# Kernel tuning notes

Measured on AMD Instinct MI355X. Metric: run time of the kernel, lower is better.

Reference implementation:

```python
import jax, jax.numpy as jnp
from jax import lax

D_MODEL = 1024
BATCH = 8
SEQ = 2048
DEPTH = 2
DEC_BATCH = 128
DEC_SEQ = 4
PAST_LEN = 16384

W_MIX = 512
N_BRANCH = 4
RG_BLOCKS = 8
RG_BLOCK = W_MIX // RG_BLOCKS
RG_CONV = 4
RG_C = 8.0
CONF_CONV = 31
POOL_WINDOWS = (2, 4, 8, 16)
POOL_GROUPS = len(POOL_WINDOWS)
POOL_GW = W_MIX // POOL_GROUPS
POOL_BUF = max(POOL_WINDOWS) - 1
SC_CONV = 3
D_FF = -(-8 * D_MODEL // (3 * 256)) * 256
IN_COLS = 8 * W_MIX + N_BRANCH * D_MODEL
ALPHA = (2 * DEPTH) ** 0.25
BETA = (8 * DEPTH) ** -0.25
LN_EPS = 1e-5


def layer_norm(x, g, b):
    xf = x.astype(jnp.float32)
    mu = jnp.mean(xf, axis=-1, keepdims=True)
    var = jnp.mean(jnp.square(xf - mu), axis=-1, keepdims=True)
    y = (xf - mu) * lax.rsqrt(var + LN_EPS) * g.astype(jnp.float32) + b.astype(jnp.float32)
    return y.astype(x.dtype)


def causal_dwconv(buf, x, w):
    xp = jnp.concatenate([buf.astype(x.dtype), x], axis=1)
    y = lax.conv_general_dilated(xp, w[:, None, :].astype(x.dtype), window_strides=(1,), padding="VALID",
                                 dimension_numbers=("NWC", "WIO", "NWC"), feature_group_count=x.shape[-1])
    return y, xp[:, -(w.shape[0] - 1):]


def rg_lru(x, h0, w_a, b_a, w_x, b_x, lam):
    bsz, t = x.shape[0], x.shape[1]
    xb = x.reshape(bsz, t, RG_BLOCKS, RG_BLOCK)
    r = jax.nn.sigmoid(jnp.einsum('btnc,ncd->btnd', xb, w_a).reshape(bsz, t, W_MIX) + b_a)
    i = jax.nn.sigmoid(jnp.einsum('btnc,ncd->btnd', xb, w_x).reshape(bsz, t, W_MIX) + b_x)
    log_a = -RG_C * r.astype(jnp.float32) * jax.nn.softplus(-lam.astype(jnp.float32))
    a = jnp.exp(log_a)
    mult = jnp.sqrt(-jnp.expm1(2.0 * log_a))
    b = mult * (i * x).astype(jnp.float32)
    b = b.at[:, 0].add(a[:, 0] * h0.astype(jnp.float32))

    def combine(left, right):
        return (left[0] * right[0], right[0] * left[1] + right[1])

    _, h = lax.associative_scan(combine, (a, b), axis=1)
    return h.astype(x.dtype), h[:, -1].astype(x.dtype)


def pool_mixer(buf, c, start, pool_w, pool_scale):
    bsz, t = c.shape[0], c.shape[1]
    p = jnp.concatenate([buf.astype(c.dtype), c], axis=1).astype(jnp.float32)
    cs = jnp.concatenate([jnp.zeros_like(p[:, :1]), jnp.cumsum(p, axis=1)], axis=1)
    pos = start + jnp.arange(t)
    outs = []
    for g, w in enumerate(POOL_WINDOWS):
        sl = slice(g * POOL_GW, (g + 1) * POOL_GW)
        hi = cs[:, POOL_BUF + 1:POOL_BUF + 1 + t, sl]
        lo = cs[:, POOL_BUF + 1 - w:POOL_BUF + 1 - w + t, sl]
        cnt = jnp.minimum(w, pos + 1).astype(jnp.float32)[None, :, None]
        outs.append((hi - lo) / cnt - p[:, POOL_BUF:, sl])
    m = jnp.concatenate(outs, axis=-1).astype(c.dtype).reshape(bsz, t, POOL_GROUPS, POOL_GW)
    y = jnp.einsum('btgc,gcd->btgd', m, pool_w).reshape(bsz, t, W_MIX) * pool_scale
    return y, p[:, -POOL_BUF:].astype(c.dtype)


def run_layer(x, h0, rg_buf, cf_buf, pool_buf, sc_buf, start,
              w_in, rg_conv_w, rg_conv_b, rg_w_a, rg_b_a, rg_w_x, rg_b_x, rg_lambda,
              cf_conv_w, cf_conv_b, cf_ln_g, cf_ln_b, pool_w, pool_scale, sc_conv_w,
              w_branch, w_out, ln1_g, ln1_b, w_ff_gate, w_ff_up, w_ff_down, ln2_g, ln2_b):
    z = x @ w_in
    a_x, a_gate, b_val, b_gate, c_in, d_b, d_c, d_h, gates = jnp.split(
        z, [W_MIX * k for k in range(1, 9)], axis=-1)
    a_conv, rg_buf_new = causal_dwconv(rg_buf, a_x, rg_conv_w)
    a_h, h_new = rg_lru(a_conv + rg_conv_b, h0, rg_w_a, rg_b_a, rg_w_x, rg_b_x, rg_lambda)
    y_a = a_h * jax.nn.gelu(a_gate)
    glu = b_val * jax.nn.sigmoid(b_gate)
    b_conv, cf_buf_new = causal_dwconv(cf_buf, glu, cf_conv_w)
    y_b = jax.nn.silu(layer_norm(b_conv + cf_conv_b, cf_ln_g, cf_ln_b))
    y_c, pool_buf_new = pool_mixer(pool_buf, c_in, start, pool_w, pool_scale)
    sc_conv, sc_buf_new = causal_dwconv(sc_buf, d_c * d_h, sc_conv_w)
    y_d = d_b * sc_conv
    gate_parts = jnp.split(gates, N_BRANCH, axis=-1)
    branches = (y_a, y_b, y_c, y_d)
    merged = jax.nn.sigmoid(gate_parts[0]) * (branches[0] @ w_branch[0])
    for n in range(1, N_BRANCH):
        merged = merged + jax.nn.sigmoid(gate_parts[n]) * (branches[n] @ w_branch[n])
    x = layer_norm(ALPHA * x + merged @ w_out, ln1_g, ln1_b)
    f = (jax.nn.silu(x @ w_ff_gate) * (x @ w_ff_up)) @ w_ff_down
    x = layer_norm(ALPHA * x + f, ln2_g, ln2_b)
    return x, h_new, rg_buf_new, cf_buf_new, pool_buf_new, sc_buf_new


def setup_inputs(seed: int = 0) -> dict:
    key = jax.random.key(seed)
    ks = iter(jax.random.split(key, 40))
    nrm = lambda shape, s: jax.random.normal(next(ks), shape, jnp.float32) * s
    u = jax.random.uniform(next(ks), (DEPTH, W_MIX), jnp.float32, 0.9, 0.999)
    a_base = u ** (1.0 / RG_C)
    rg_lambda = jnp.log(a_base) - jnp.log1p(-a_base)
    return {
        "x_prompt": nrm((BATCH, SEQ, D_MODEL), 1.0),
        "x_sample": nrm((DEC_BATCH, DEC_SEQ, D_MODEL), 1.0),
        "state_rglru_h": nrm((DEPTH, DEC_BATCH, W_MIX), 0.5),
        "state_rglru_conv": nrm((DEPTH, DEC_BATCH, RG_CONV - 1, W_MIX), 1.0),
        "state_conformer_conv": nrm((DEPTH, DEC_BATCH, CONF_CONV - 1, W_MIX), 0.5),
        "state_pool": nrm((DEPTH, DEC_BATCH, POOL_BUF, W_MIX), 1.0),
        "state_shortconv": nrm((DEPTH, DEC_BATCH, SC_CONV - 1, W_MIX), 1.0),
        "w_in": nrm((DEPTH, D_MODEL, IN_COLS), D_MODEL ** -0.5),
        "rg_conv_w": nrm((DEPTH, RG_CONV, W_MIX), RG_CONV ** -0.5),
        "rg_conv_b": nrm((DEPTH, W_MIX), 0.01),
        "rg_w_a": nrm((DEPTH, RG_BLOCKS, RG_BLOCK, RG_BLOCK), RG_BLOCK ** -0.5),
        "rg_b_a": nrm((DEPTH, W_MIX), 0.01),
        "rg_w_x": nrm((DEPTH, RG_BLOCKS, RG_BLOCK, RG_BLOCK), RG_BLOCK ** -0.5),
        "rg_b_x": nrm((DEPTH, W_MIX), 0.01),
        "rg_lambda": rg_lambda,
        "cf_conv_w": nrm((DEPTH, CONF_CONV, W_MIX), CONF_CONV ** -0.5),
        "cf_conv_b": nrm((DEPTH, W_MIX), 0.01),
        "cf_ln_g": 1.0 + nrm((DEPTH, W_MIX), 0.02),
        "cf_ln_b": nrm((DEPTH, W_MIX), 0.02),
        "pool_w": nrm((DEPTH, POOL_GROUPS, POOL_GW, POOL_GW), POOL_GW ** -0.5),
        "pool_scale": 1.0 + nrm((DEPTH, W_MIX), 0.1),
        "sc_conv_w": nrm((DEPTH, SC_CONV, W_MIX), SC_CONV ** -0.5),
        "w_branch": nrm((DEPTH, N_BRANCH, W_MIX, D_MODEL), BETA * W_MIX ** -0.5),
        "w_out": nrm((DEPTH, D_MODEL, D_MODEL), BETA * D_MODEL ** -0.5),
        "ln1_g": 1.0 + nrm((DEPTH, D_MODEL), 0.02),
        "ln1_b": nrm((DEPTH, D_MODEL), 0.02),
        "w_ff_gate": nrm((DEPTH, D_MODEL, D_FF), D_MODEL ** -0.5),
        "w_ff_up": nrm((DEPTH, D_MODEL, D_FF), D_MODEL ** -0.5),
        "w_ff_down": nrm((DEPTH, D_FF, D_MODEL), BETA * D_FF ** -0.5),
        "ln2_g": 1.0 + nrm((DEPTH, D_MODEL), 0.02),
        "ln2_b": nrm((DEPTH, D_MODEL), 0.02),
    }


def reference(x_prompt, x_sample, state_rglru_h, state_rglru_conv, state_conformer_conv, state_pool,
              state_shortconv, w_in, rg_conv_w, rg_conv_b, rg_w_a, rg_b_a, rg_w_x, rg_b_x, rg_lambda,
              cf_conv_w, cf_conv_b, cf_ln_g, cf_ln_b, pool_w, pool_scale, sc_conv_w, w_branch, w_out,
              ln1_g, ln1_b, w_ff_gate, w_ff_up, w_ff_down, ln2_g, ln2_b):
    weights = (w_in, rg_conv_w, rg_conv_b, rg_w_a, rg_b_a, rg_w_x, rg_b_x, rg_lambda,
               cf_conv_w, cf_conv_b, cf_ln_g, cf_ln_b, pool_w, pool_scale, sc_conv_w,
               w_branch, w_out, ln1_g, ln1_b, w_ff_gate, w_ff_up, w_ff_down, ln2_g, ln2_b)
    bp = x_prompt.shape[0]
    dt = x_prompt.dtype
    yp, ys = x_prompt, x_sample
    p_new = [[] for _ in range(5)]
    s_new = [[] for _ in range(5)]
    for l in range(DEPTH):
        wl = [w[l] for w in weights]
        zero_states = (jnp.zeros((bp, W_MIX), dt),
                       jnp.zeros((bp, RG_CONV - 1, W_MIX), dt),
                       jnp.zeros((bp, CONF_CONV - 1, W_MIX), dt),
                       jnp.zeros((bp, POOL_BUF, W_MIX), dt),
                       jnp.zeros((bp, SC_CONV - 1, W_MIX), dt))
        outp = run_layer(yp, *zero_states, 0, *wl)
        outs = run_layer(ys, state_rglru_h[l], state_rglru_conv[l], state_conformer_conv[l],
                         state_pool[l], state_shortconv[l], PAST_LEN, *wl)
        yp, ys = outp[0], outs[0]
        for k in range(5):
            p_new[k].append(outp[k + 1])
            s_new[k].append(outs[k + 1])
    p_h, p_rgc, p_cf, p_pool, p_sc = [jnp.stack(v, axis=0) for v in p_new]
    s_h, s_rgc, s_cf, s_pool, s_sc = [jnp.stack(v, axis=0) for v in s_new]
    return (yp, ys, p_h, p_rgc, p_cf, p_pool, p_sc, s_h, s_rgc, s_cf, s_pool, s_sc)
```

## Files before the change

### kernel.hip

```cpp
#include <hip/hip_runtime.h>
#include <cstdio>
#include <cstdint>

#ifndef PROBE_REP
#define PROBE_REP 0
#endif
#define NREP(k) (1 + ((PROBE_REP >> (k)) & 1))
#ifndef PROBE2
#define PROBE2 0
#endif
#define NREP2(j) (1 + ((PROBE2 >> (j)) & 1))
#ifndef MK_SPLIT
#define MK_SPLIT 0
#endif

constexpr int DM = 1024, WMIX = 512, NPB = 8, SEQ = 2048, NSB = 128, DSEQ = 4;
constexpr int MP = NPB * SEQ, MS = NSB * DSEQ, M = MP + MS;
constexpr int FF = 2816, INC = 8192, ZC = 3072, YC = 2048, GC = 4096;
constexpr float LN_EPS = 1e-5f, ALPHA = 1.41421356237f;
constexpr size_t O_Y = 0, O_PH = (size_t)M * DM, O_PRGC = O_PH + 8192, O_PCF = O_PRGC + 24576, O_PPOOL = O_PCF + 245760, O_PSC = O_PPOOL + 122880,
                 O_SH = O_PSC + 16384, O_SRGC = O_SH + 131072, O_SCF = O_SRGC + 393216, O_SPOOL = O_SCF + 3932160, O_SSC = O_SPOOL + 1966080, O_END = O_SSC + 262144;
static_assert(O_END == 24403968, "output map");

__device__ __forceinline__ int opqv(int v) { asm volatile("" : "+v"(v)); return v; }
__device__ __forceinline__ int lane_now() { int l; asm volatile("v_mbcnt_lo_u32_b32 %0, -1, 0\n\tv_mbcnt_hi_u32_b32 %0, -1, %0" : "=v"(l)); return l; }
__device__ __forceinline__ int opqs(int v) { asm volatile("" : "+s"(v)); return v; }
namespace pg8 {
#define PG8_LAS __attribute__((address_space(3)))
typedef unsigned short bf16_t;
typedef short bf16x8 __attribute__((ext_vector_type(8)));
typedef float f32x4 __attribute__((ext_vector_type(4)));
typedef float f32x2 __attribute__((ext_vector_type(2)));
typedef unsigned u32x4 __attribute__((ext_vector_type(4)));
typedef unsigned u32x2 __attribute__((ext_vector_type(2)));
typedef _Float16 f16x4 __attribute__((ext_vector_type(4)));
typedef _Float16 f16x8 __attribute__((ext_vector_type(8)));
constexpr int BM = 256, BK = 64, HALF = 128, HTB = HALF * BK * 2, STAGE_BYTES = 8 * HTB, NXCD = 8, WGM = 8;

__host__ __device__ __forceinline__ int lds_byte(int r, int c) { const int st = (r >> 4) * 2 + (c >> 5), rr = r & 15, cc = c & 31, ob = rr * 64 + cc * 2; return st * 1024 + (ob ^ (((ob >> 9) & 1) << 5)); }
__host__ __device__ __forceinline__ void stage_rc(int b, int& R, int& C) { const int st = b / 1024, sb = b % 1024, swz = sb ^ (((sb >> 9) & 1) << 5); R = (st >> 1) * 16 + swz / 64; C = (st & 1) * 32 + (swz % 64) / 2; }
__host__ __device__ __forceinline__ int perm32(int rho) { const int n = rho >> 4, i = rho & 15; return 8 * (i >> 2) + 4 * n + (i & 3); }

struct Unit { int pm, pn, nt, mode, aux; long offA, offB; };
struct Gemm { const bf16_t* A; const bf16_t* Bt; int lda, ldb; };

enum { SK_PLAIN = 0, SK_P3 = 1, SK_P4 = 2, SK_P6 = 3 };
struct UnitOrder {
    int kind, nN, nwgP, nS, ntP, G, c; long offA_s;
    __device__ __forceinline__ void init(int kind_, int N_, int K_, int G_, int c_, long offA_s_, bool prompt = true, bool sample = true) { kind = kind_; nN = N_ / BM; nwgP = prompt ? 64 * nN : 0; ntP = K_ / BK; G = G_; c = c_; offA_s = offA_s_;
        nS = !sample ? 0 : kind_ == SK_PLAIN ? 2 * nN : kind_ == SK_P3 ? 32 : kind_ == SK_P4 ? 128 : 88; }
    __device__ __forceinline__ bool next(int i, Unit& u, const Gemm& g) const {
        const long L = (long)i * G + c; const long ra = (long)BM * g.lda * 2, rb = (long)BM * g.ldb * 2;
        if (L < nwgP) {
            int wgid = (int)L; { const int q = nwgP / NXCD, xcd = wgid % NXCD, off = wgid / NXCD; wgid = xcd * q + off; }
            const int nig = WGM * nN; u.pm = (wgid / nig) * WGM + ((wgid % nig) % WGM); u.pn = (wgid % nig) / WGM;
            u.nt = ntP; u.mode = 0; u.aux = 0; u.offA = u.pm * ra; u.offB = u.pn * rb; return true; }
        const int s = (int)(L - nwgP); if (s >= nS) return false;
        if (kind == SK_PLAIN) { u.pm = 64 + (s & 1); u.pn = s >> 1; u.nt = ntP; u.mode = 0; u.aux = 0; u.offA = u.pm * ra; u.offB = u.pn * rb; }
        else if (kind == SK_P3) { const int n = s & 3, tile = s >> 2; u.pm = 64 + (tile & 1); u.pn = tile >> 1; u.nt = 8; u.mode = 1; u.aux = n; u.offA = u.pm * ra + 1024 * n; u.offB = u.pn * rb + 1024 * n; }
        else if (kind == SK_P4) { const int ch = s & 15, tile = s >> 4, n = ch >> 2, kin = (ch & 3) * 256; u.pm = 64 + (tile & 1); u.pn = tile >> 1; u.nt = 4; u.mode = 1; u.aux = ch;
            u.offA = offA_s + ((long)(n * 512 + (u.pm - 64) * 256) * 1024 + kin) * 2; u.offB = u.pn * rb + kin * 2; }
        else { const int ch = s % 11, tile = s / 11; u.pm = 64 + (tile & 1); u.pn = tile >> 1; u.nt = 4; u.mode = 1; u.aux = ch; u.offA = u.pm * ra + 512 * ch; u.offB = u.pn * rb + 512 * ch; }
        return true;
    }
};

__device__ __forceinline__ unsigned cvt_pk_bf16(float lo, float hi) { unsigned r; asm volatile("v_cvt_pk_bf16_f32 %0, %1, %2" : "=v"(r) : "v"(lo), "v"(hi)); return r; }
__device__ __forceinline__ float sigmoidf_fast(float x) { return __builtin_amdgcn_rcpf(1.0f + __builtin_amdgcn_exp2f(-1.44269504089f * x)); }
__device__ __forceinline__ float gelu_tanh(float x) { const float t = x * x, y = x * fmaf(t, -0.10294324f, -2.3022082f); return x * __builtin_amdgcn_rcpf(1.0f + __builtin_amdgcn_exp2f(y)); }

__device__ __forceinline__ void acc_zero(f32x4 (&acc)[2][2][4][2]) {
#pragma unroll
    for (int a = 0; a < 2; ++a)
#pragma unroll
        for (int b = 0; b < 2; ++b)
#pragma unroll
            for (int m = 0; m < 4; ++m)
#pragma unroll
                for (int n = 0; n < 2; ++n) acc[a][b][m][n] = (f32x4){0.f, 0.f, 0.f, 0.f};
}
__device__ __forceinline__ float* state_ptr(float* out, int R, int keep, int layer, size_t p_off, size_t s_off) {
    if (R < MP) { const int b = R >> 11, j = (R & 2047) - (2048 - keep); return j < 0 ? nullptr : out + p_off + (size_t)((layer * 8 + b) * keep + j) * 512; }
    const int s = (R - MP) >> 2, j = (R & 3) + keep - 4; return j < 0 ? nullptr : out + s_off + (size_t)((layer * 128 + s) * keep + j) * 512;
}

struct EpiMix {
    static constexpr bool PERM = true, MIDK = false;
    __device__ __forceinline__ void init(f32x4 (&acc)[2][2][4][2], const Unit&, int, int) const { acc_zero(acc); }
    bf16_t* Z; float* out; int layer;
    __device__ __forceinline__ void midk(f32x4 (&)[2][2][4][2], const Unit&, int, int, int, int, int) const {}
    __device__ __forceinline__ void operator()(f32x4 (&acc)[2][2][4][2], const Unit& u, int wr, int wc, int fr_, int fq_) const {
        const int lane_ = lane_now(), fr = lane_ & 15, fq = lane_ >> 4; (void)fr_; (void)fq_;
        const int pn = u.pn; int type, zcol, keep = 0, scol = 0; size_t poff = 0, soff = 0;
        if (pn < 2) { type = 0; zcol = 256 * pn; keep = 3; scol = zcol; poff = O_PRGC; soff = O_SRGC; }
        else if (pn < 4) { type = 1; zcol = 512 + 256 * (pn - 2); }
        else if (pn < 8) { type = 2; zcol = 1024 + 128 * (pn - 4); keep = 30; scol = 128 * (pn - 4); poff = O_PCF; soff = O_SCF; }
// ... 222 lines not shown
    const int aoff = lds_byte(wr * 64 + fr, fq * 8), boff = lds_byte(wc * 32 + fr, fq * 8);
#define PG8_SA(b, h) (((b) * 2 + (h)) * HTB)
#define PG8_SB(b, h) ((4 + (b) * 2 + (h)) * HTB)
#define PG8_STAGE(bufoff, gbase, voff) do { _Pragma("unroll") for (int _i = 0; _i < 2; ++_i) \
        __builtin_amdgcn_global_load_lds((const unsigned*)((const char*)(gbase) + (voff)[_i]), (PG8_LAS unsigned*)(lds + (bufoff) + ldsw + _i * 8192), 16, 0, 0); } while (0)
#define PG8_LDA(dst, b, h) do { _Pragma("unroll") for (int m = 0; m < 4; ++m) _Pragma("unroll") for (int k = 0; k < 2; ++k) dst[m][k] = *(const PG8_LAS bf16x8*)(lds + PG8_SA(b, h) + aoff + m * 2048 + k * 1024); } while (0)
#define PG8_LDB(dst, b, h) do { _Pragma("unroll") for (int n = 0; n < 2; ++n) _Pragma("unroll") for (int k = 0; k < 2; ++k) dst[n][k] = *(const PG8_LAS bf16x8*)(lds + PG8_SB(b, h) + boff + n * 2048 + k * 1024); } while (0)
#define PG8_MMA(ai, bj, At, Bt) do { __builtin_amdgcn_s_setprio(1); _Pragma("unroll") for (int m = 0; m < 4; ++m) _Pragma("unroll") for (int n = 0; n < 2; ++n) _Pragma("unroll") for (int k = 0; k < 2; ++k) \
        acc[ai][bj][m][n] = __builtin_amdgcn_mfma_f32_16x16x32_bf16(Bt[n][k], At[m][k], acc[ai][bj][m][n], 0, 0, 0); __builtin_amdgcn_s_setprio(0); } while (0)
#define PG8_WAIT_V(n) asm volatile("s_waitcnt vmcnt(" #n ")" ::: "memory")
#define PG8_WAIT_L(n) asm volatile("s_waitcnt lgkmcnt(" #n ")" ::: "memory")
#define PG8_BAR __builtin_amdgcn_s_barrier()
#define PG8_SCHED __builtin_amdgcn_sched_barrier(0)
    Unit cur, nxt; int ui = 0;
    if (!S.next(0, cur, g)) return;
    f32x4 acc[2][2][4][2];
    E.init(acc, cur, wr, wc);
    bf16x8 At[4][2], B0[2][2], B1[2][2];
    const char* cA = (const char*)g.A + cur.offA; const char* cB = (const char*)g.Bt + cur.offB;
    PG8_STAGE(PG8_SB(0, 0), cB, voffB); PG8_STAGE(PG8_SB(0, 1), cB + hstepB, voffB); PG8_STAGE(PG8_SA(0, 0), cA, voffA); PG8_STAGE(PG8_SA(0, 1), cA + hstepA, voffA);
    if (wr == 1) PG8_BAR;
    PG8_WAIT_V(2); PG8_BAR;
    PG8_STAGE(PG8_SB(1, 0), cB + kstep, voffB); PG8_STAGE(PG8_SA(1, 0), cA + kstep, voffA); PG8_STAGE(PG8_SB(1, 1), cB + hstepB + kstep, voffB);
    PG8_WAIT_V(6); PG8_BAR;
    for (;;) {
        const bool has_next = S.next(ui + 1, nxt, g);
        const char* nA = has_next ? (const char*)g.A + nxt.offA : cA; const char* nB = has_next ? (const char*)g.Bt + nxt.offB : cB;
        const int nt = cur.nt, TSEG = Epi::MIDK ? 8 : nt;
        for (int t0 = 0; t0 < nt; t0 += TSEG) {
        if constexpr (Epi::MIDK) { if (t0 != 0) { PG8_SCHED; E.midk(acc, cur, t0 / TSEG - 1, wr, wc, 0, 0); PG8_SCHED; } }
#pragma unroll 1
        for (int t = t0; t < t0 + TSEG; t += 2) {
            const bool last = (t == nt - 2);
            const char* a1 = cA + (size_t)(t + 1) * kstep;
            const char* a2 = last ? nA : cA + (size_t)(t + 2) * kstep; const char* b2 = last ? nB : cB + (size_t)(t + 2) * kstep;
            const char* a3 = a2 + kstep; const char* b3 = b2 + kstep;
            PG8_LDB(B0, 0, 0); PG8_LDB(B1, 0, 1); PG8_SCHED; PG8_LDA(At, 0, 0); PG8_STAGE(PG8_SA(1, 1), a1 + hstepA, voffA);
            PG8_WAIT_V(8); PG8_WAIT_L(0); PG8_BAR; PG8_MMA(0, 0, At, B0); PG8_MMA(0, 1, At, B1); PG8_BAR; PG8_SCHED;
            PG8_LDA(At, 0, 1); PG8_STAGE(PG8_SB(0, 0), b2, voffB); PG8_STAGE(PG8_SB(0, 1), b2 + hstepB, voffB); PG8_STAGE(PG8_SA(0, 0), a2, voffA);
            PG8_WAIT_V(8); PG8_WAIT_L(0); PG8_BAR; PG8_MMA(1, 0, At, B0); PG8_MMA(1, 1, At, B1); PG8_BAR; PG8_SCHED;
            PG8_LDB(B0, 1, 0); PG8_LDB(B1, 1, 1); PG8_SCHED; PG8_LDA(At, 1, 0); PG8_STAGE(PG8_SA(0, 1), a2 + hstepA, voffA);
            PG8_WAIT_V(8); PG8_WAIT_L(0); PG8_BAR; PG8_MMA(0, 0, At, B0); PG8_MMA(0, 1, At, B1); PG8_BAR; PG8_SCHED;
            PG8_LDA(At, 1, 1); PG8_STAGE(PG8_SB(1, 0), b3, voffB); PG8_STAGE(PG8_SB(1, 1), b3 + hstepB, voffB); PG8_STAGE(PG8_SA(1, 0), a3, voffA);
            PG8_WAIT_V(8); PG8_WAIT_L(0); PG8_BAR; PG8_MMA(1, 0, At, B0); PG8_MMA(1, 1, At, B1); PG8_BAR; PG8_SCHED;
        }
        }
        if constexpr (ALIGN_EPI) { if (wr == 0) PG8_BAR; }
        E(acc, cur, wr, wc, 0, 0);
        if (!has_next) break;
        cur = nxt; cA = nA; cB = nB; ++ui;
        E.init(acc, cur, wr, wc);
        if constexpr (ALIGN_EPI) { if (wr == 1) PG8_BAR; }
    }
    PG8_WAIT_V(0);
    if constexpr (!ALIGN_EPI) { if (wr == 0) PG8_BAR; }
    PG8_BAR;
#undef PG8_SA
#undef PG8_SB
#undef PG8_STAGE
#undef PG8_LDA
#undef PG8_LDB
#undef PG8_MMA
#undef PG8_WAIT_V
#undef PG8_WAIT_L
#undef PG8_BAR
#undef PG8_SCHED
}
}

constexpr int NWAVES = 8;
constexpr int NPHASE = 19;
constexpr size_t MiB = 1u << 20;
constexpr size_t WS_CTL = 0, CTL_ZERO_BYTES = 1 * MiB;
constexpr size_t WS_WA = 1 * MiB;
constexpr size_t WS_XB = 18 * MiB;
constexpr size_t WS_Y = 51 * MiB;
constexpr size_t WS_ZG = 117 * MiB;
constexpr size_t WS_BT3 = 249 * MiB, WS_BT4 = 253 * MiB, WS_BT5 = WS_WA, WS_BT6 = WS_ZG + 108 * MiB;
constexpr size_t WS_MB4S = WS_WA + 13 * MiB;
constexpr size_t WS_SLAB = WS_Y;
constexpr size_t WS_END = 255 * MiB;
static_assert(WS_XB + (size_t)M * DM * 2 <= WS_Y && WS_Y + (size_t)M * YC * 2 <= WS_ZG && WS_ZG + (size_t)M * GC * 2 <= WS_BT3 && WS_SLAB + (size_t)16 * 512 * DM * 4 <= WS_Y + 40 * MiB && WS_Y + 40 * MiB + 4 * 512 * 1024 <= WS_ZG, "ws map");
static_assert((size_t)M * FF * 2 <= 108 * MiB && WS_BT5 + (size_t)2 * FF * DM * 2 <= WS_MB4S && WS_MB4S + 4 * MiB <= WS_XB && WS_BT6 + (size_t)DM * FF * 2 <= WS_BT3, "ws map 2");
constexpr int CW_TMO = 0, CW_CODE = 1, CW_BAR = 4096, CW_SEAM = 16384, SEAM_BANK = 8192;
constexpr size_t WS_XCH = WS_Y + 40 * MiB;
constexpr int XLDS_OFF = 131072 + 1024;
constexpr int RING_OFF = 0, RING_BYTES = 131072;
constexpr int LDSCTL_OFF = RING_BYTES, MISC_OFF = LDSCTL_OFF + 320;
constexpr int LDS_BYTES = 147456;

#define GAS __attribute__((address_space(1)))
#define LAS __attribute__((address_space(3)))
typedef unsigned short bf16;
typedef unsigned v4u __attribute__((ext_vector_type(4)));
typedef unsigned v2u __attribute__((ext_vector_type(2)));
typedef float f32x4 __attribute__((ext_vector_type(4)));
typedef float f32x2 __attribute__((ext_vector_type(2)));
typedef short bf16x8 __attribute__((ext_vector_type(8)));
typedef GAS unsigned gu32;
#define RLX_AGENT __ATOMIC_RELAXED, __HIP_MEMORY_SCOPE_AGENT
#define LDS_WAIT() asm volatile("s_waitcnt lgkmcnt(0)" ::: "memory")
#define VM_WAIT() asm volatile("s_waitcnt vmcnt(0)" ::: "memory")
__device__ __forceinline__ unsigned pk2(float lo, float hi) { return pg8::cvt_pk_bf16(lo, hi); }
__device__ __forceinline__ float bflo(unsigned v) { return __uint_as_float(v << 16); }
__device__ __forceinline__ float bfhi(unsigned v) { return __uint_as_float(v & 0xffff0000u); }
__device__ __forceinline__ float bf1(unsigned short h) { return __uint_as_float((unsigned)h << 16); }
__device__ __forceinline__ unsigned short f2bf(float f) { return (unsigned short)(pg8::cvt_pk_bf16(f, 0.f) & 0xffffu); }

#define XB_TMO      128
#define XB_XCNT(j)  (256  + 64 * (j))
#define XB_XSUB(j)  (1280 + 64 * (j))
#define XB_XGEN(j)  (2304 + 64 * (j))
#define XB_TOP      3328
#define XB_TOPGEN   3392
#define XCD_BAR_WORDS 3456
#define XB_SPIN_CAP (1u << 18)
// ... 149 lines not shown
#pragma unroll
            for (int j = 0; j < 4; ++j) o[64 * j] = (v2u){pk2(v[k][j].x, v[k][j].y), pk2(v[k][j].z, v[k][j].w)}; } }
}
__device__ __forceinline__ void ln_rows(Frame& F, const float* V, float* O, const float* g, const float* b, bf16* XB, const float* sbase, const float* slab, int nslab) {
    const int gw = F.bid * NWAVES + F.wave, NGW = F.G * NWAVES;
    f32x4 gv[4], bv[4];
#pragma unroll
    for (int j = 0; j < 4; ++j) { gv[j] = ((const GAS f32x4*)g)[F.lane + 64 * j]; bv[j] = ((const GAS f32x4*)b)[F.lane + 64 * j]; }
    for (int m = MP + gw; m < M; m += NGW) {
        const GAS f32x4* xr = (const GAS f32x4*)(V + (size_t)m * DM) + F.lane; GAS f32x4* orow = (GAS f32x4*)(O + (size_t)m * DM) + F.lane;
        f32x4 v[4]; float s = 0.f;
#pragma unroll
        for (int j = 0; j < 4; ++j) v[j] = xr[64 * j];
        if (m >= MP) { const GAS f32x4* br = (const GAS f32x4*)(sbase + (size_t)(m - MP) * DM) + F.lane;
#pragma unroll
            for (int j = 0; j < 4; ++j) v[j] = br[64 * j] * ALPHA;
            for (int sl = 0; sl < nslab; ++sl) { const GAS f32x4* sr = (const GAS f32x4*)(slab + ((size_t)sl * 512 + (m - MP)) * DM) + F.lane;
#pragma unroll
                for (int j = 0; j < 4; ++j) v[j] += sr[64 * j]; } }
#pragma unroll
        for (int j = 0; j < 4; ++j) s += (v[j].x + v[j].y) + (v[j].z + v[j].w);
        const float mean = wave_sum(s, F.lane) * (1.f / DM); float s2 = 0.f;
#pragma unroll
        for (int j = 0; j < 4; ++j) { v[j] = v[j] - mean; s2 += (v[j].x * v[j].x + v[j].y * v[j].y) + (v[j].z * v[j].z + v[j].w * v[j].w); }
        const float rstd = __builtin_amdgcn_rsqf(wave_sum(s2, F.lane) * (1.f / DM) + LN_EPS);
#pragma unroll
        for (int j = 0; j < 4; ++j) { v[j] = v[j] * rstd * gv[j] + bv[j]; orow[64 * j] = v[j]; }
        if (XB) { GAS v2u* o = (GAS v2u*)(XB + (size_t)m * DM) + F.lane;
#pragma unroll
            for (int j = 0; j < 4; ++j) o[64 * j] = (v2u){pk2(v[j].x, v[j].y), pk2(v[j].z, v[j].w)}; }
    }
}

__device__ __forceinline__ float softplusf_acc(float x) { return fmaxf(x, 0.f) + log1pf(__expf(-fabsf(x))); }
__device__ __forceinline__ float expm1_neg(float x) {
    const float p = x * (1.f + x * (0.5f + x * (1.f / 6.f + x * (1.f / 24.f + x * (1.f / 120.f + x * (1.f / 720.f + x * (1.f / 5040.f)))))));
    return x > -0.25f ? p : __expf(x) - 1.f;
}
constexpr int PATCH_STRIDE = 144;

struct ALane {
    float cwD[4], cbD, ba, bx, ck;
    bf16x8 Ba[4][2], Bx[4][2];
};
constexpr int PATCH_BYTES = 5120, ASLOT_OFF = 8 * PATCH_BYTES;
__device__ __forceinline__ void a_setup(Frame& F, int layer, int n, int q, ALane& L) {
    const int c = F.lane & 15, kg = F.lane >> 4, och = 64 * n + 16 * q + c;
    const float* cw = F.in[I_RGCW] + (size_t)layer * 4 * 512 + 64 * n; const float* cb = F.in[I_RGCB] + layer * 512 + 64 * n;
#pragma unroll
    for (int j = 0; j < 4; ++j) L.cwD[j] = cw[j * 512 + 16 * q + c];
    L.cbD = cb[16 * q + c];
    L.ck = 8.0f * softplusf_acc(-F.in[I_LAM][layer * 512 + och]);
    const float* wa = F.in[I_RGWA] + ((size_t)layer * 8 + n) * 4096 + 16 * q + c; const float* wx = F.in[I_RGWX] + ((size_t)layer * 8 + n) * 4096 + 16 * q + c;
    float wav[16], wxv[16], cbv[16];
#pragma unroll
    for (int e = 0; e < 16; ++e) { const int k = (e < 8 ? 8 * kg + e : 32 + 8 * kg + (e - 8)); wav[e] = wa[k * 64]; wxv[e] = wx[k * 64]; cbv[e] = cb[k]; }
#pragma unroll
    for (int j = 0; j < 4; ++j) { float t[16];
#pragma unroll
        for (int e = 0; e < 16; ++e) t[e] = cw[j * 512 + (e < 8 ? 8 * kg + e : 32 + 8 * kg + (e - 8))];
        L.Ba[j][0] = __builtin_bit_cast(bf16x8, (v4u){pk2(wav[0] * t[0], wav[1] * t[1]), pk2(wav[2] * t[2], wav[3] * t[3]), pk2(wav[4] * t[4], wav[5] * t[5]), pk2(wav[6] * t[6], wav[7] * t[7])});
        L.Ba[j][1] = __builtin_bit_cast(bf16x8, (v4u){pk2(wav[8] * t[8], wav[9] * t[9]), pk2(wav[10] * t[10], wav[11] * t[11]), pk2(wav[12] * t[12], wav[13] * t[13]), pk2(wav[14] * t[14], wav[15] * t[15])});
        L.Bx[j][0] = __builtin_bit_cast(bf16x8, (v4u){pk2(wxv[0] * t[0], wxv[1] * t[1]), pk2(wxv[2] * t[2], wxv[3] * t[3]), pk2(wxv[4] * t[4], wxv[5] * t[5]), pk2(wxv[6] * t[6], wxv[7] * t[7])});
        L.Bx[j][1] = __builtin_bit_cast(bf16x8, (v4u){pk2(wxv[8] * t[8], wxv[9] * t[9]), pk2(wxv[10] * t[10], wxv[11] * t[11]), pk2(wxv[12] * t[12], wxv[13] * t[13]), pk2(wxv[14] * t[14], wxv[15] * t[15])}); }
    float sa = 0.f, sx = 0.f;
#pragma unroll
// ... 230 lines not shown
        const float mv = (gsel == 0 ? s2 * 0.5f : gsel == 1 ? s4 * 0.25f : gsel == 2 ? s8 * 0.125f : s16 * 0.0625f) - pb[k];
        (Yr + (size_t)r * YC + 1024)[ch] = f2bf(mv); }
#pragma unroll
    for (int r = 0; r < 4; ++r) (Yr + (size_t)r * YC + 1536)[ch] = f2bf(dbv[r] * (w0 * u[r] + w1 * u[r + 1] + w2 * u[r + 2]));
    __syncthreads();
    if (F.wave < 4) ln_silu_row(obuf + F.wave * 512, F.in[I_CFG] + layer * 512, F.in[I_CFBB] + layer * 512, Yr + (size_t)F.wave * YC + 512, F.lane);
}

struct Args { const float* in[31]; float* out; unsigned char* ws; int ph_lo, ph_hi; };
__global__ void __launch_bounds__(NWAVES * 64, 2) hybrid_fwd(Args args) {
    extern __shared__ __attribute__((aligned(16))) unsigned char lds[];
    Frame F;
    F.lds = (LAS unsigned char*)lds;
    F.MISC = (volatile LAS unsigned*)(F.lds + MISC_OFF);
    const int wave0 = __builtin_amdgcn_readfirstlane((int)threadIdx.x >> 6);
    F.lane = lane_now(); F.wave = wave0; F.tid = F.wave * 64 + F.lane;
    F.G = gridDim.x; F.bid = blockIdx.x;
    F.ws = args.ws; F.out = args.out; F.ctl = (gu32*)(args.ws + WS_CTL);
    F.in = args.in;
    for (int u = F.tid; u < (LDS_BYTES - LDSCTL_OFF) / 4; u += NWAVES * 64) ((LAS unsigned*)(F.lds + LDSCTL_OFF))[u] = 0u;
    __syncthreads();
    XcdBarrier bar; bar.bar = (unsigned*)(F.ctl + CW_BAR); bar.x = 0; bar.st = nullptr;
    if (!MK_SPLIT) bar = xcd_barrier_post((unsigned*)(F.ctl + CW_BAR), F.MISC + 8);
    const int lo = args.ph_lo, hi = args.ph_hi;
#define IN(k) (lo <= (k) && (k) < hi)
#define REFRESH() do { F.lane = lane_now(); F.wave = opqs(wave0); F.tid = F.wave * 64 + F.lane; F.bid = opqs((int)blockIdx.x); } while (0)
#define SEAM(k) do { if (IN(k) && IN((k) + 1)) xcd_barrier(bar); } while (0)
    bf16* WA = (bf16*)(F.ws + WS_WA); bf16* XB = (bf16*)(F.ws + WS_XB); bf16* Y = (bf16*)(F.ws + WS_Y); bf16* Zm = (bf16*)(F.ws + WS_ZG); _Float16* Gb = (_Float16*)(F.ws + WS_ZG);
    bf16* Hb = (bf16*)(F.ws + WS_ZG); bf16* Bt3 = (bf16*)(F.ws + WS_BT3); bf16* Bt4 = (bf16*)(F.ws + WS_BT4); bf16* Bt5 = (bf16*)(F.ws + WS_BT5); bf16* Bt6 = (bf16*)(F.ws + WS_BT6);

    if (IN(0)) { REFRESH(); convert_matrix<RM_WIN>(F, F.in[I_WIN], DM, INC, WA, DM, 0, 0, F.bid * NWAVES + F.wave, F.G * NWAVES, 0, 0, F.G == 256 ? 128 : 0); REFRESH(); x_to_bf16(F, XB); }
    SEAM(0);

    for (int l = 0; l < 2; ++l) {
        const int pb = 1 + 9 * l;
        if (IN(pb + 0)) for (int rep = 0; rep < NREP(0); ++rep) { if (rep) xcd_barrier(bar); pg8::Gemm g{XB, WA, DM, DM}; pg8::UnitOrder S; S.init(pg8::SK_PLAIN, 4096, DM, F.G, F.bid, 0); pg8::EpiMix E{Zm, F.out, l};
            pg8::gemm_phase<pg8::EpiMix, pg8::UnitOrder, true>(F.lds + RING_OFF, g, S, E, wave0);
            if (F.G == 256 && F.bid >= 32) {
                REFRESH(); const int gw = (F.bid - 32) * NWAVES + F.wave, NGW = 224 * NWAVES; const float* wbr = F.in[I_WBR] + (size_t)l * 4 * 512 * 1024;
                convert_matrix<RM_ID>(F, wbr, 512, 1024, Bt3, 2048, 0, 0, gw, NGW, 0);
                convert_matrix<RM_ID>(F, wbr + (size_t)512 * 1024, 512, 1024, Bt3, 2048, 512, 0, gw, NGW, 256);
                convert_matrix<RM_ID>(F, wbr + (size_t)3 * 512 * 1024, 512, 1024, Bt3, 2048, 1536, 0, gw, NGW, 512);
                convert_matrix<RM_ID>(F, F.in[I_WOUT] + (size_t)l * DM * DM, DM, DM, Bt4, DM, 0, 0, gw, NGW, 768);
                REFRESH(); compose_pool(F, l, Bt3, gw, NGW, 1280);
                REFRESH(); convert_matrix<RM_WIN>(F, F.in[I_WIN] + (size_t)l * DM * INC, DM, INC, WA, DM, 0, 0, gw, NGW, 0, 128, 128); } }
        SEAM(pb + 0);
        if (IN(pb + 1)) for (int rep = 0; rep < NREP(1); ++rep) { if (rep) xcd_barrier(bar);
            __syncthreads(); REFRESH();
            for (int r2 = 0; r2 < NREP2(0); ++r2) for (int it = F.bid; it < 256; it += F.G) { a_prompt_item(F, l, it, Zm, Y); __syncthreads(); }
            REFRESH();
            for (int r2 = 0; r2 < NREP2(1); ++r2) for (int it = (F.bid + 128) % F.G; it < 128; it += F.G) a_sample_task(F, l, 8 * it + F.wave, Zm, Y);
            __syncthreads(); REFRESH();
            const bool rebal = F.G == 256, gemm_wg = rebal && F.bid >= 128 && F.bid < 160;
            for (int r2 = 0; r2 < NREP2(2); ++r2) { if (!gemm_wg) for (int it = F.bid; it < 256; it += F.G) { b_prompt_item(F, l, it, Zm, Y); __syncthreads(); }
                if (rebal && F.bid >= 160 && F.bid < 192) { b_prompt_item(F, l, F.bid - 32, Zm, Y); __syncthreads(); } }
            REFRESH();
            for (int r2 = 0; r2 < NREP2(3); ++r2) { if (!gemm_wg) for (int it = F.bid; it < 256; it += F.G) { cd_prompt_item(F, l, it, Zm, Y); __syncthreads(); }
                if (rebal && F.bid >= 192 && F.bid < 224) { cd_prompt_item(F, l, F.bid - 64, Zm, Y); __syncthreads(); } }
            REFRESH();
            for (int r2 = 0; r2 < NREP2(4); ++r2) for (int it = F.bid; it < 128; it += F.G) { s_sample_item(F, l, it, Zm, Y); __syncthreads(); }
            if (F.G == 256 && F.bid >= 128 && F.bid < 160) {
                pg8::Gemm g{XB, WA + (size_t)4096 * DM, DM, DM}; pg8::UnitOrder S; S.init(pg8::SK_PLAIN, 4096, DM, 32, F.bid - 128, 0, false, true); pg8::EpiGate E{Gb};
                pg8::gemm_phase<pg8::EpiGate, pg8::UnitOrder, true>(F.lds + RING_OFF, g, S, E, wave0); }
            REFRESH();
            const float* wbr = F.in[I_WBR] + (size_t)l * 4 * 512 * 1024;
            if (F.G != 256) { const int gw = F.bid * NWAVES + F.wave, NGW = F.G * NWAVES;
                convert_matrix<RM_ID>(F, wbr, 512, 1024, Bt3, 2048, 0, 0, gw, NGW); convert_matrix<RM_ID>(F, wbr + (size_t)512 * 1024, 512, 1024, Bt3, 2048, 512, 0, gw, NGW);
                convert_matrix<RM_ID>(F, wbr + (size_t)3 * 512 * 1024, 512, 1024, Bt3, 2048, 1536, 0, gw, NGW); convert_matrix<RM_ID>(F, F.in[I_WOUT] + (size_t)l * DM * DM, DM, DM, Bt4, DM, 0, 0, gw, NGW);
                REFRESH(); compose_pool(F, l, Bt3, gw, NGW); }
        }
        SEAM(pb + 1);
        if (IN(pb + 2)) for (int rep = 0; rep < NREP(2); ++rep) { if (rep) xcd_barrier(bar); pg8::Gemm g{XB, WA + (size_t)4096 * DM, DM, DM}; pg8::UnitOrder S; S.init(pg8::SK_PLAIN, 4096, DM, F.G, F.bid, 0, true, F.G != 256); pg8::EpiGate E{Gb};
            pg8::gemm_phase<pg8::EpiGate, pg8::UnitOrder, true>(F.lds + RING_OFF, g, S, E, wave0); }
        SEAM(pb + 2);
        if (IN(pb + 3)) for (int rep = 0; rep < NREP(3); ++rep) { if (rep) xcd_barrier(bar); pg8::Gemm g{Y, Bt3, 2048, 2048}; pg8::UnitOrder S; S.init(pg8::SK_P3, DM, 2048, F.G, F.bid, 0); pg8::EpiMerge E{Gb, XB, (bf16*)(F.ws + WS_MB4S)};
            pg8::gemm_phase<pg8::EpiMerge, pg8::UnitOrder, true>(F.lds + RING_OFF, g, S, E, wave0);
            if (F.G == 256 && F.bid >= 32 && rep + 1 == NREP(3)) {
                REFRESH(); const int gw = (F.bid - 32) * NWAVES + F.wave, NGW = 224 * NWAVES;
                convert_matrix<RM_GU>(F, F.in[I_WG] + (size_t)l * DM * FF, DM, FF, Bt5, DM, 0, 0, gw, NGW, 0);
                convert_matrix<RM_GU>(F, F.in[I_WU] + (size_t)l * DM * FF, DM, FF, Bt5, DM, 0, 128, gw, NGW, 1408); } }
        SEAM(pb + 3);
        if (IN(pb + 4)) for (int rep = 0; rep < 1; ++rep) { pg8::Gemm g{XB, Bt4, DM, DM}; pg8::UnitOrder S; S.init(pg8::SK_P4, DM, DM, F.G, F.bid, (long)(WS_MB4S - WS_XB));
            pg8::EpiRes E{l == 0 ? F.in[I_XP] : F.out, F.out, XB, F.in[I_LN1G] + l * DM, F.in[I_LN1B] + l * DM, (float*)(F.ws + WS_SLAB),
                          pg8::PanelStats{(unsigned*)(F.ws + WS_XCH + (size_t)(2 * l) * 512 * 1024), (unsigned*)(F.ctl + CW_SEAM + (2 * l) * SEAM_BANK)}, F.lds + XLDS_OFF, wave0};
            pg8::gemm_phase<pg8::EpiRes, pg8::UnitOrder, true>(F.lds + RING_OFF, g, S, E, wave0);
}
        SEAM(pb + 4);
        if (IN(pb + 5)) for (int rep = 0; rep < NREP(5); ++rep) { if (rep) xcd_barrier(bar);
            REFRESH();
            ln_rows(F, F.out, rep + 1 < NREP(5) ? (float*)(F.ws + WS_Y) : F.out, F.in[I_LN1G] + l * DM, F.in[I_LN1B] + l * DM, rep + 1 < NREP(5) ? nullptr : XB, l == 0 ? F.in[I_XS] : F.out + (size_t)MP * DM, (const float*)(F.ws + WS_SLAB), 16);
            REFRESH();
            if (F.G != 256) { const int gw = F.bid * NWAVES + F.wave, NGW = F.G * NWAVES;
                convert_matrix<RM_GU>(F, F.in[I_WG] + (size_t)l * DM * FF, DM, FF, Bt5, DM, 0, 0, gw, NGW); convert_matrix<RM_GU>(F, F.in[I_WU] + (size_t)l * DM * FF, DM, FF, Bt5, DM, 0, 128, gw, NGW);
                convert_matrix<RM_ID>(F, F.in[I_WD] + (size_t)l * FF * DM, FF, DM, Bt6, FF, 0, 0, gw, NGW); }
        }
        SEAM(pb + 5);
        if (IN(pb + 6)) for (int rep = 0; rep < NREP(6); ++rep) { if (rep) xcd_barrier(bar); pg8::Gemm g{XB, Bt5, DM, DM}; pg8::UnitOrder S; S.init(pg8::SK_PLAIN, 2 * FF, DM, F.G, F.bid, 0); pg8::EpiSwi E{Hb};
            pg8::gemm_phase<pg8::EpiSwi, pg8::UnitOrder, true>(F.lds + RING_OFF, g, S, E, wave0);
            if (F.G == 256 && F.bid >= 172 && rep + 1 == NREP(6)) {
                REFRESH(); const int gw = (F.bid - 172) * NWAVES + F.wave, NGW = 84 * NWAVES;
                convert_matrix<RM_ID>(F, F.in[I_WD] + (size_t)l * FF * DM, FF, DM, Bt6, FF, 0, 0, gw, NGW, 0);
            } }
        SEAM(pb + 6);
        if (IN(pb + 7)) for (int rep = 0; rep < 1; ++rep) { pg8::Gemm g{Hb, Bt6, FF, FF}; pg8::UnitOrder S; S.init(pg8::SK_P6, DM, FF, F.G, F.bid, 0); pg8::EpiRes E{F.out, F.out, l == 0 ? XB : nullptr, F.in[I_LN2G] + l * DM, F.in[I_LN2B] + l * DM, (float*)(F.ws + WS_SLAB),
                          pg8::PanelStats{(unsigned*)(F.ws + WS_XCH + (size_t)(2 * l + 1) * 512 * 1024), (unsigned*)(F.ctl + CW_SEAM + (2 * l + 1) * SEAM_BANK)}, F.lds + XLDS_OFF, wave0};
            pg8::gemm_phase<pg8::EpiRes, pg8::UnitOrder, true>(F.lds + RING_OFF, g, S, E, wave0);
            if (F.G == 256 && F.bid >= 88 && l == 0) {
                REFRESH(); convert_matrix<RM_WIN>(F, F.in[I_WIN] + (size_t)DM * INC, DM, INC, WA, DM, 0, 0, (F.bid - 88) * NWAVES + F.wave, 168 * NWAVES, 0, 0, 128); } }
        SEAM(pb + 7);
        if (IN(pb + 8)) for (int rep = 0; rep < NREP(8); ++rep) { if (rep) xcd_barrier(bar);
            REFRESH();
            ln_rows(F, F.out, rep + 1 < NREP(8) ? (float*)(F.ws + WS_Y) : F.out, F.in[I_LN2G] + l * DM, F.in[I_LN2B] + l * DM, (l == 0 && rep + 1 == NREP(8)) ? XB : nullptr, F.out + (size_t)MP * DM, (const float*)(F.ws + WS_SLAB), 11);
            REFRESH();
            if (l == 0 && F.G != 256) convert_matrix<RM_WIN>(F, F.in[I_WIN] + (size_t)DM * INC, DM, INC, WA, DM, 0, 0, F.bid * NWAVES + F.wave, F.G * NWAVES);
        }
        if (l == 0) SEAM(pb + 8);
    }
#undef IN
#undef SEAM
#undef REFRESH
}

extern "C" void kernel_launch(void* const* d_in, const int* in_sizes, int n_in, void* d_out, int out_size, void* d_ws, size_t ws_size, hipStream_t stream) {
    static int grid = 0;
    if (grid == 0) {
        if (n_in != 31 || out_size != (int)O_END || ws_size < WS_END) { fprintf(stderr, "kernel_launch: unexpected sizes n_in %d out %d ws %zu\n", n_in, out_size, ws_size); grid = -1; return; }
        int dev = 0, cus = 0, per_cu = 0;
        if (hipGetDevice(&dev) != hipSuccess || hipDeviceGetAttribute(&cus, hipDeviceAttributeMultiprocessorCount, dev) != hipSuccess) { grid = -1; return; }
        if (hipFuncSetAttribute((const void*)hybrid_fwd, hipFuncAttributeMaxDynamicSharedMemorySize, LDS_BYTES) != hipSuccess) { fprintf(stderr, "kernel_launch: hipFuncSetAttribute failed\n"); grid = -1; return; }
        if (hipOccupancyMaxActiveBlocksPerMultiprocessor(&per_cu, (const void*)hybrid_fwd, NWAVES * 64, LDS_BYTES) != hipSuccess || per_cu < 1)
            fprintf(stderr, "kernel_launch: occupancy query reports %d workgroups per CU\n", per_cu);
        (void)hipGetLastError();
        grid = cus;
    }
    if (grid < 0) return;
    if (hipMemsetAsync((char*)d_ws + WS_CTL, 0, CTL_ZERO_BYTES, stream) != hipSuccess) { fprintf(stderr, "kernel_launch: memset failed\n"); return; }
    Args a{};
    for (int i = 0; i < 31; ++i) a.in[i] = (const float*)d_in[i];
    a.out = (float*)d_out; a.ws = (unsigned char*)d_ws;
#if MK_SPLIT
    for (int ph = 0; ph < NPHASE; ++ph) { a.ph_lo = ph; a.ph_hi = ph + 1; hipLaunchKernelGGL(hybrid_fwd, dim3(grid), dim3(NWAVES * 64), LDS_BYTES, stream, a); }
#else
    a.ph_lo = 0; a.ph_hi = NPHASE;
    hipLaunchKernelGGL(hybrid_fwd, dim3(grid), dim3(NWAVES * 64), LDS_BYTES, stream, a);
#endif
}
```

Before: 1.823 ms.

## Replace grid barriers after LayerNorm with counter-based readiness for sample-row tiles

On the full-grid path, the LayerNorm phases that precede the SwiGLU GEMM and the next layer's input projection are merged into the GEMM phase. The grid-wide seams between them are removed. Each workgroup bumps a release counter after its LayerNorm rows, and the GEMM waits on that counter only before prefetching the sample-group tiles (pm >= 64), which depend on all workgroups' LN output. This is meant to cut two grid barriers per layer and let prompt-tile GEMM work start immediately. It assumes prompt tiles only read LN rows the same workgroup produced, and it adds a spin wait with a timeout fallback.

```diff
diff --git a/kernel.hip b/kernel.hip
--- a/kernel.hip
+++ b/kernel.hip
@@ -46,7 +46,7 @@
 
 enum { SK_PLAIN = 0, SK_P3 = 1, SK_P4 = 2, SK_P6 = 3 };
 struct UnitOrder {
-    int kind, nN, nwgP, nS, ntP, G, c; long offA_s;
+    int kind, nN, nwgP, nS, ntP, G, c; long offA_s; const unsigned* ready = nullptr; unsigned need = 0;
     __device__ __forceinline__ void init(int kind_, int N_, int K_, int G_, int c_, long offA_s_, bool prompt = true, bool sample = true) { kind = kind_; nN = N_ / BM; nwgP = prompt ? 64 * nN : 0; ntP = K_ / BK; G = G_; c = c_; offA_s = offA_s_;
         nS = !sample ? 0 : kind_ == SK_PLAIN ? 2 * nN : kind_ == SK_P3 ? 32 : kind_ == SK_P4 ? 128 : 88; }
     __device__ __forceinline__ bool next(int i, Unit& u, const Gemm& g) const {
@@ -62,6 +62,14 @@
             u.offA = offA_s + ((long)(n * 512 + (u.pm - 64) * 256) * 1024 + kin) * 2; u.offB = u.pn * rb + kin * 2; }
         else { const int ch = s % 11, tile = s / 11; u.pm = 64 + (tile & 1); u.pn = tile >> 1; u.nt = 4; u.mode = 1; u.aux = ch; u.offA = u.pm * ra + 512 * ch; u.offB = u.pn * rb + 512 * ch; }
         return true;
+    }
+    __device__ __forceinline__ void a_ready(const Unit& u, int wid) const {
+        if (ready == nullptr || u.pm < 64) return;
+        if (wid == 0) { unsigned spins = 0;
+            while ((unsigned)__builtin_amdgcn_readfirstlane(__hip_atomic_load(ready, __ATOMIC_RELAXED, __HIP_MEMORY_SCOPE_AGENT)) < need) { __builtin_amdgcn_s_sleep(2); if (++spins > (1u << 20)) break; }
+            __builtin_amdgcn_fence(__ATOMIC_ACQUIRE, "agent");
+            asm volatile("s_waitcnt vmcnt(0)" ::: "memory"); }
+        asm volatile("" ::: "memory"); __builtin_amdgcn_s_barrier(); asm volatile("" ::: "memory");
     }
 };
 
@@ -350,6 +358,7 @@
 #pragma unroll 1
         for (int t = t0; t < t0 + TSEG; t += 2) {
             const bool last = (t == nt - 2);
+            if (last && has_next) S.a_ready(nxt, wid);
             const char* a1 = cA + (size_t)(t + 1) * kstep;
             const char* a2 = last ? nA : cA + (size_t)(t + 2) * kstep; const char* b2 = last ? nB : cB + (size_t)(t + 2) * kstep;
             const char* a3 = a2 + kstep; const char* b3 = b2 + kstep;
@@ -400,6 +409,7 @@
 constexpr size_t WS_END = 255 * MiB;
 static_assert(WS_XB + (size_t)M * DM * 2 <= WS_Y && WS_Y + (size_t)M * YC * 2 <= WS_ZG && WS_ZG + (size_t)M * GC * 2 <= WS_BT3 && WS_SLAB + (size_t)16 * 512 * DM * 4 <= WS_Y + 40 * MiB && WS_Y + 40 * MiB + 4 * 512 * 1024 <= WS_ZG, "ws map");
 static_assert((size_t)M * FF * 2 <= 108 * MiB && WS_BT5 + (size_t)2 * FF * DM * 2 <= WS_MB4S && WS_MB4S + 4 * MiB <= WS_XB && WS_BT6 + (size_t)DM * FF * 2 <= WS_BT3, "ws map 2");
+constexpr int CW_RDY = 12288;
 constexpr int CW_TMO = 0, CW_CODE = 1, CW_BAR = 4096, CW_SEAM = 16384, SEAM_BANK = 8192;
 constexpr size_t WS_XCH = WS_Y + 40 * MiB;
 constexpr int XLDS_OFF = 131072 + 1024;
@@ -615,6 +625,10 @@
     }
 }
 
+__device__ __forceinline__ void publish_ready(Frame& F, gu32* ctr) {
+    VM_WAIT(); __syncthreads();
+    if (F.tid == 0) { __builtin_amdgcn_fence(__ATOMIC_RELEASE, "agent"); asm volatile("s_waitcnt vmcnt(0)" ::: "memory"); __hip_atomic_fetch_add((unsigned*)ctr, 1u, __ATOMIC_RELAXED, __HIP_MEMORY_SCOPE_AGENT); }
+}
 __device__ __forceinline__ float softplusf_acc(float x) { return fmaxf(x, 0.f) + log1pf(__expf(-fabsf(x))); }
 __device__ __forceinline__ float expm1_neg(float x) {
     const float p = x * (1.f + x * (0.5f + x * (1.f / 6.f + x * (1.f / 24.f + x * (1.f / 120.f + x * (1.f / 720.f + x * (1.f / 5040.f)))))));
@@ -911,9 +925,14 @@
     if (IN(0)) { REFRESH(); convert_matrix<RM_WIN>(F, F.in[I_WIN], DM, INC, WA, DM, 0, 0, F.bid * NWAVES + F.wave, F.G * NWAVES, 0, 0, F.G == 256 ? 128 : 0); REFRESH(); x_to_bf16(F, XB); }
     SEAM(0);
 
+    const bool fast = F.G == 256;
     for (int l = 0; l < 2; ++l) {
         const int pb = 1 + 9 * l;
-        if (IN(pb + 0)) for (int rep = 0; rep < NREP(0); ++rep) { if (rep) xcd_barrier(bar); pg8::Gemm g{XB, WA, DM, DM}; pg8::UnitOrder S; S.init(pg8::SK_PLAIN, 4096, DM, F.G, F.bid, 0); pg8::EpiMix E{Zm, F.out, l};
+        if (IN(pb + 0)) for (int rep = 0; rep < NREP(0); ++rep) { if (rep) xcd_barrier(bar);
+            if (fast && l == 1 && rep == 0) { REFRESH();
+                ln_rows(F, F.out, F.out, F.in[I_LN2G], F.in[I_LN2B], XB, F.out + (size_t)MP * DM, (const float*)(F.ws + WS_SLAB), 11); publish_ready(F, F.ctl + CW_RDY + 64 * 1); }
+            pg8::Gemm g{XB, WA, DM, DM}; pg8::UnitOrder S; S.init(pg8::SK_PLAIN, 4096, DM, F.G, F.bid, 0); pg8::EpiMix E{Zm, F.out, l};
+            if (fast && l == 1) { S.ready = (const unsigned*)(F.ctl + CW_RDY + 64 * 1); S.need = (unsigned)F.G; }
             pg8::gemm_phase<pg8::EpiMix, pg8::UnitOrder, true>(F.lds + RING_OFF, g, S, E, wave0);
             if (F.G == 256 && F.bid >= 32) {
                 REFRESH(); const int gw = (F.bid - 32) * NWAVES + F.wave, NGW = 224 * NWAVES; const float* wbr = F.in[I_WBR] + (size_t)l * 4 * 512 * 1024;
@@ -965,7 +984,7 @@
             pg8::gemm_phase<pg8::EpiRes, pg8::UnitOrder, true>(F.lds + RING_OFF, g, S, E, wave0);
 }
         SEAM(pb + 4);
-        if (IN(pb + 5)) for (int rep = 0; rep < NREP(5); ++rep) { if (rep) xcd_barrier(bar);
+        if (IN(pb + 5) && !fast) for (int rep = 0; rep < NREP(5); ++rep) { if (rep) xcd_barrier(bar);
             REFRESH();
             ln_rows(F, F.out, rep + 1 < NREP(5) ? (float*)(F.ws + WS_Y) : F.out, F.in[I_LN1G] + l * DM, F.in[I_LN1B] + l * DM, rep + 1 < NREP(5) ? nullptr : XB, l == 0 ? F.in[I_XS] : F.out + (size_t)MP * DM, (const float*)(F.ws + WS_SLAB), 16);
             REFRESH();
@@ -973,8 +992,12 @@
                 convert_matrix<RM_GU>(F, F.in[I_WG] + (size_t)l * DM * FF, DM, FF, Bt5, DM, 0, 0, gw, NGW); convert_matrix<RM_GU>(F, F.in[I_WU] + (size_t)l * DM * FF, DM, FF, Bt5, DM, 0, 128, gw, NGW);
                 convert_matrix<RM_ID>(F, F.in[I_WD] + (size_t)l * FF * DM, FF, DM, Bt6, FF, 0, 0, gw, NGW); }
         }
-        SEAM(pb + 5);
-        if (IN(pb + 6)) for (int rep = 0; rep < NREP(6); ++rep) { if (rep) xcd_barrier(bar); pg8::Gemm g{XB, Bt5, DM, DM}; pg8::UnitOrder S; S.init(pg8::SK_PLAIN, 2 * FF, DM, F.G, F.bid, 0); pg8::EpiSwi E{Hb};
+        if (!fast) SEAM(pb + 5);
+        if (IN(pb + 6)) for (int rep = 0; rep < NREP(6); ++rep) { if (rep) xcd_barrier(bar);
+            if (fast && rep == 0) { REFRESH();
+                ln_rows(F, F.out, F.out, F.in[I_LN1G] + l * DM, F.in[I_LN1B] + l * DM, XB, l == 0 ? F.in[I_XS] : F.out + (size_t)MP * DM, (const float*)(F.ws + WS_SLAB), 16); publish_ready(F, F.ctl + CW_RDY + 64 * (2 * l)); }
+            pg8::Gemm g{XB, Bt5, DM, DM}; pg8::UnitOrder S; S.init(pg8::SK_PLAIN, 2 * FF, DM, F.G, F.bid, 0); pg8::EpiSwi E{Hb};
+            if (fast) { S.ready = (const unsigned*)(F.ctl + CW_RDY + 64 * (2 * l)); S.need = (unsigned)F.G; }
             pg8::gemm_phase<pg8::EpiSwi, pg8::UnitOrder, true>(F.lds + RING_OFF, g, S, E, wave0);
             if (F.G == 256 && F.bid >= 172 && rep + 1 == NREP(6)) {
                 REFRESH(); const int gw = (F.bid - 172) * NWAVES + F.wave, NGW = 84 * NWAVES;
@@ -987,13 +1010,13 @@
             if (F.G == 256 && F.bid >= 88 && l == 0) {
                 REFRESH(); convert_matrix<RM_WIN>(F, F.in[I_WIN] + (size_t)DM * INC, DM, INC, WA, DM, 0, 0, (F.bid - 88) * NWAVES + F.wave, 168 * NWAVES, 0, 0, 128); } }
         SEAM(pb + 7);
-        if (IN(pb + 8)) for (int rep = 0; rep < NREP(8); ++rep) { if (rep) xcd_barrier(bar);
+        if (IN(pb + 8) && !(fast && l == 0)) for (int rep = 0; rep < NREP(8); ++rep) { if (rep) xcd_barrier(bar);
             REFRESH();
             ln_rows(F, F.out, rep + 1 < NREP(8) ? (float*)(F.ws + WS_Y) : F.out, F.in[I_LN2G] + l * DM, F.in[I_LN2B] + l * DM, (l == 0 && rep + 1 == NREP(8)) ? XB : nullptr, F.out + (size_t)MP * DM, (const float*)(F.ws + WS_SLAB), 11);
             REFRESH();
             if (l == 0 && F.G != 256) convert_matrix<RM_WIN>(F, F.in[I_WIN] + (size_t)DM * INC, DM, INC, WA, DM, 0, 0, F.bid * NWAVES + F.wave, F.G * NWAVES);
         }
-        if (l == 0) SEAM(pb + 8);
+        if (l == 0 && !fast) SEAM(pb + 8);
     }
 #undef IN
 #undef SEAM
```

After: 1.807 ms. No clear change (-0.8%).
